# Kernel tuning notes

Measured on AMD Instinct MI355X. Metric: run time of the kernel, lower is better.

## Reference

```python
"""One inference step of a hybrid streaming encoder trunk (DEPTH layers, Hymba-style parallel head groups).

Per layer (sandwich RMSNorm around every sub-layer, post-norm output added to the residual):
  h = RMSNorm_pre(x); z = h @ w_in  (ONE combined projection, columns partitioned:
      [q_A | k_A | v_A | forget_A | q_B | k_B | v_B])
  group A (8 heads x 64): forgetting attention (FoX), per-frame causal, logit += C[t]-C[s],
      C = cumsum log sigmoid(w_f.x + b_f); swept in 128-query blocks; no other positional code.
  group B (8 heads x 64): chunked attention over own chunk + previous 8 chunks (CHUNK=64) with a
      learned per-head relative-position bias indexed by clipped distance t-s.
  per-group RMSNorm on each head-group output, concat, ONE output projection w_out.
  x += RMSNorm_post(mix);  x += RMSNorm_post(SwiGLU(RMSNorm_pre(x))).

Inputs:
  x_prompt (BATCH, SEQ, D_MODEL)         first chunks of new streams, positions 0..SEQ-1
  x_sample (DEC_BATCH, DEC_SEQ, D_MODEL) next frames of running streams, positions PAST_LEN..
  cache_a_k, cache_a_v (DEPTH, DEC_BATCH, PAST_LEN, N_HEADS_A, HEAD_DIM)   FoX K/V rows
  cache_a_logf        (DEPTH, DEC_BATCH, PAST_LEN, N_HEADS_A)              FoX log-forget per row/head
  cache_b_k, cache_b_v (DEPTH, DEC_BATCH, min(8*CHUNK, PAST_LEN), N_HEADS_B, HEAD_DIM)  chunk-band K/V
  weights with a leading DEPTH axis.
Output tuple:
  y_prompt (BATCH, SEQ, D_MODEL), y_sample (DEC_BATCH, DEC_SEQ, D_MODEL),
  new_a_k_prompt, new_a_v_prompt (DEPTH, BATCH, SEQ, N_HEADS_A, HEAD_DIM), new_a_logf_prompt (DEPTH, BATCH, SEQ, N_HEADS_A),
  new_b_k_prompt, new_b_v_prompt (DEPTH, BATCH, min(8*CHUNK, SEQ), N_HEADS_B, HEAD_DIM),
  new_a_k_sample, new_a_v_sample (DEPTH, DEC_BATCH, DEC_SEQ, N_HEADS_A, HEAD_DIM), new_a_logf_sample (DEPTH, DEC_BATCH, DEC_SEQ, N_HEADS_A),
  new_b_k_sample, new_b_v_sample (DEPTH, DEC_BATCH, DEC_SEQ, N_HEADS_B, HEAD_DIM)
"""
import functools
import jax, jax.numpy as jnp
from jax import lax

D_MODEL = 1024
BATCH = 16
SEQ = 2048
DEPTH = 1
DEC_BATCH = 8
DEC_SEQ = 16
PAST_LEN = 1024

CHUNK = 64
HEAD_DIM = 64
N_HEADS_A = 8
N_HEADS_B = 8
WIDTH_A = N_HEADS_A * HEAD_DIM
WIDTH_B = N_HEADS_B * HEAD_DIM
MIX_WIDTH = WIDTH_A + WIDTH_B
Q_BLOCK = 128
LEFT_CHUNKS = 8
LEFT_REACH = LEFT_CHUNKS * CHUNK
BAND = LEFT_REACH + CHUNK
REL_CLIP = 128
D_FF = -(-(8 * D_MODEL) // (3 * 256)) * 256
D_IN = 3 * WIDTH_A + N_HEADS_A + 3 * WIDTH_B
EPS = 1e-6
SCALE = HEAD_DIM ** -0.5


def rmsnorm(x, g):
    xf = x.astype(jnp.float32)
    y = xf * lax.rsqrt(jnp.mean(xf * xf, axis=-1, keepdims=True) + EPS)
    return (y * g.astype(jnp.float32)).astype(x.dtype)


def project_in(h, w_in, b_forget):
    z = h @ w_in
    splits = [WIDTH_A, 2 * WIDTH_A, 3 * WIDTH_A, 3 * WIDTH_A + N_HEADS_A,
              3 * WIDTH_A + N_HEADS_A + WIDTH_B, 3 * WIDTH_A + N_HEADS_A + 2 * WIDTH_B]
    qa, ka, va, fa, qb, kb, vb = jnp.split(z, splits, axis=-1)
    heads = lambda t, n: t.reshape(t.shape[:-1] + (n, HEAD_DIM))
    logf = jax.nn.log_sigmoid((fa + b_forget).astype(jnp.float32))
    return (heads(qa, N_HEADS_A), heads(ka, N_HEADS_A), heads(va, N_HEADS_A), logf,
            heads(qb, N_HEADS_B), heads(kb, N_HEADS_B), heads(vb, N_HEADS_B))


def attend(q, k, v, bias, valid):
    s = jnp.einsum('bqhd,bkhd->bhqk', q, k).astype(jnp.float32) * SCALE + bias
    s = jnp.where(valid, s, -jnp.inf)
    p = jax.nn.softmax(s, axis=-1)
    return jnp.einsum('bhqk,bkhd->bqhd', p.astype(v.dtype), v)


def rel_bias_matrix(rel_bias, dist):
    idx = jnp.clip(dist, -REL_CLIP, REL_CLIP) + REL_CLIP
    return rel_bias[:, idx].astype(jnp.float32)


def fox_prompt(q, k, v, logf):
    b, s = q.shape[0], q.shape[1]
    nb = s // Q_BLOCK
    c = jnp.cumsum(logf, axis=1).transpose(0, 2, 1)
    q_blocks = q.reshape(b, nb, Q_BLOCK, N_HEADS_A, HEAD_DIM).transpose(1, 0, 2, 3, 4)
    c_blocks = c.reshape(b, N_HEADS_A, nb, Q_BLOCK).transpose(2, 0, 1, 3)
    spos = jnp.arange(s)

    def one_block(args):
        qb_, cq, blk = args
        tpos = blk * Q_BLOCK + jnp.arange(Q_BLOCK)
        bias = cq[..., :, None] - c[..., None, :]
        valid = spos[None, :] <= tpos[:, None]
        return attend(qb_, k, v, bias, valid)

    out = lax.map(one_block, (q_blocks, c_blocks, jnp.arange(nb)))
    return out.transpose(1, 0, 2, 3, 4).reshape(b, s, N_HEADS_A, HEAD_DIM)


def fox_sample(q, k, v, logf, cache_k, cache_v, cache_logf):
    p_len, t_len = cache_k.shape[1], q.shape[1]
    k_all = jnp.concatenate([cache_k, k], axis=1)
    v_all = jnp.concatenate([cache_v, v], axis=1)
    c = jnp.cumsum(jnp.concatenate([cache_logf.astype(jnp.float32), logf], axis=1), axis=1)
    c = c.transpose(0, 2, 1)
    bias = c[..., p_len:, None] - c[..., None, :]
    valid = jnp.arange(p_len + t_len)[None, :] <= (p_len + jnp.arange(t_len))[:, None]
    return attend(q, k_all, v_all, bias, valid)


def band_prompt(q, k, v, rel_bias):
    b, s = q.shape[0], q.shape[1]
    nc = s // CHUNK
    pad = ((0, 0), (LEFT_REACH, 0), (0, 0), (0, 0))
    kp, vp = jnp.pad(k, pad), jnp.pad(v, pad)
    i = jnp.arange(CHUNK)
    j = jnp.arange(BAND)
    bias = rel_bias_matrix(rel_bias, i[:, None] + LEFT_REACH - j[None, :])

    def one_chunk(ci):
        start = ci * CHUNK
        qc = lax.dynamic_slice_in_dim(q, start, CHUNK, axis=1)
        kband = lax.dynamic_slice_in_dim(kp, start, BAND, axis=1)
        vband = lax.dynamic_slice_in_dim(vp, start, BAND, axis=1)
        valid = (start + j - LEFT_REACH) >= 0
        return attend(qc, kband, vband, bias, valid[None, :])

    out = lax.map(one_chunk, jnp.arange(nc))
    return out.transpose(1, 0, 2, 3, 4).reshape(b, s, N_HEADS_B, HEAD_DIM)


def band_sample(q, k, v, rel_bias, cache_k, cache_v):
    l_len, t_len = cache_k.shape[1], q.shape[1]
    k_all = jnp.concatenate([cache_k, k], axis=1)
    v_all = jnp.concatenate([cache_v, v], axis=1)
    dist = jnp.arange(t_len)[:, None] + l_len - jnp.arange(l_len + t_len)[None, :]
    bias = rel_bias_matrix(rel_bias, dist)
    return attend(q, k_all, v_all, bias, True)


def trunk_layer(x, fox_fn, band_fn, norm_mix_pre, w_in, b_forget, gain_out_a, gain_out_b,
                w_out, norm_mix_post, norm_ffn_pre, w_gate, w_up, w_down, norm_ffn_post):
    h = rmsnorm(x, norm_mix_pre)
    qa, ka, va, logf, qb, kb, vb = project_in(h, w_in, b_forget)
    oa = fox_fn(qa, ka, va, logf)
    ob = band_fn(qb, kb, vb)
    oa = rmsnorm(oa.reshape(oa.shape[:-2] + (WIDTH_A,)), gain_out_a)
    ob = rmsnorm(ob.reshape(ob.shape[:-2] + (WIDTH_B,)), gain_out_b)
    mix = jnp.concatenate([oa, ob], axis=-1) @ w_out
    x = x + rmsnorm(mix, norm_mix_post)
    hf = rmsnorm(x, norm_ffn_pre)
    ff = (jax.nn.silu(hf @ w_gate) * (hf @ w_up)) @ w_down
    x = x + rmsnorm(ff, norm_ffn_post)
    return x, (ka, va, logf, kb, vb)


def setup_inputs(seed: int = 0) -> dict:
    key = jax.random.key(seed)
    ks = jax.random.split(key, 20)
    nrm = jax.random.normal
    f32 = jnp.float32
    b_len = min(LEFT_REACH, PAST_LEN)
    gain = lambda k, n: 1.0 + 0.05 * nrm(k, (DEPTH, n), f32)
    return {
        "x_prompt": nrm(ks[0], (BATCH, SEQ, D_MODEL), f32),
        "x_sample": nrm(ks[1], (DEC_BATCH, DEC_SEQ, D_MODEL), f32),
        "cache_a_k": nrm(ks[2], (DEPTH, DEC_BATCH, PAST_LEN, N_HEADS_A, HEAD_DIM), f32),
        "cache_a_v": nrm(ks[3], (DEPTH, DEC_BATCH, PAST_LEN, N_HEADS_A, HEAD_DIM), f32),
        "cache_a_logf": jax.nn.log_sigmoid(4.0 + nrm(ks[4], (DEPTH, DEC_BATCH, PAST_LEN, N_HEADS_A), f32)),
        "cache_b_k": nrm(ks[5], (DEPTH, DEC_BATCH, b_len, N_HEADS_B, HEAD_DIM), f32),
        "cache_b_v": nrm(ks[6], (DEPTH, DEC_BATCH, b_len, N_HEADS_B, HEAD_DIM), f32),
        "norm_mix_pre": gain(ks[7], D_MODEL),
        "w_in": nrm(ks[8], (DEPTH, D_MODEL, D_IN), f32) * D_MODEL ** -0.5,
        "b_forget": 4.0 + 0.5 * nrm(ks[9], (DEPTH, N_HEADS_A), f32),
        "rel_bias": 0.1 * nrm(ks[10], (DEPTH, N_HEADS_B, 2 * REL_CLIP + 1), f32),
        "gain_out_a": gain(ks[11], WIDTH_A),
        "gain_out_b": gain(ks[12], WIDTH_B),
        "w_out": nrm(ks[13], (DEPTH, MIX_WIDTH, D_MODEL), f32) * MIX_WIDTH ** -0.5,
        "norm_mix_post": gain(ks[14], D_MODEL),
        "norm_ffn_pre": gain(ks[15], D_MODEL),
        "w_gate": nrm(ks[16], (DEPTH, D_MODEL, D_FF), f32) * D_MODEL ** -0.5,
        "w_up": nrm(ks[17], (DEPTH, D_MODEL, D_FF), f32) * D_MODEL ** -0.5,
        "w_down": nrm(ks[18], (DEPTH, D_FF, D_MODEL), f32) * D_FF ** -0.5,
        "norm_ffn_post": gain(ks[19], D_MODEL),
    }


def reference(x_prompt, x_sample, cache_a_k, cache_a_v, cache_a_logf, cache_b_k, cache_b_v,
              norm_mix_pre, w_in, b_forget, rel_bias, gain_out_a, gain_out_b, w_out,
              norm_mix_post, norm_ffn_pre, w_gate, w_up, w_down, norm_ffn_post):
    xp, xs = x_prompt, x_sample
    keep = min(LEFT_REACH, x_prompt.shape[1])
    pa_k, pa_v, pa_f, pb_k, pb_v = [], [], [], [], []
    sa_k, sa_v, sa_f, sb_k, sb_v = [], [], [], [], []
    for l in range(DEPTH):
        weights = (norm_mix_pre[l], w_in[l], b_forget[l], gain_out_a[l], gain_out_b[l], w_out[l],
                   norm_mix_post[l], norm_ffn_pre[l], w_gate[l], w_up[l], w_down[l], norm_ffn_post[l])
        xp, (ka, va, lf, kb, vb) = trunk_layer(
            xp, fox_prompt, functools.partial(band_prompt, rel_bias=rel_bias[l]), *weights)
        pa_k.append(ka); pa_v.append(va); pa_f.append(lf)
        pb_k.append(kb[:, kb.shape[1] - keep:]); pb_v.append(vb[:, vb.shape[1] - keep:])
        xs, (ka, va, lf, kb, vb) = trunk_layer(
            xs,
            functools.partial(fox_sample, cache_k=cache_a_k[l], cache_v=cache_a_v[l], cache_logf=cache_a_logf[l]),
            functools.partial(band_sample, rel_bias=rel_bias[l], cache_k=cache_b_k[l], cache_v=cache_b_v[l]),
            *weights)
        sa_k.append(ka); sa_v.append(va); sa_f.append(lf); sb_k.append(kb); sb_v.append(vb)
    st = jnp.stack
    return (xp, xs, st(pa_k), st(pa_v), st(pa_f), st(pb_k), st(pb_v),
            st(sa_k), st(sa_v), st(sa_f), st(sb_k), st(sb_v))
```

## Files before the change

kernel.hip:

```cpp
#include <hip/hip_runtime.h>
#include <hip/hip_cooperative_groups.h>
#include <hip/hip_bf16.h>
#include <cstdio>
#include <cstdint>
#include <cmath>
namespace cg = cooperative_groups;

constexpr int DMODEL = 1024, NB = 16, SEQ = 2048, MP = NB * SEQ  , SBATCH = 8, STOK = 16, MS = SBATCH * STOK  ;
constexpr int MTOT = MP + MS  , MPAD = 33024  , PAST = 1024, BLEN = 512;
constexpr int DFF = 2816, DIN = 3080, NQKV = 3072, NGU = 2 * DFF;
constexpr float EPS = 1e-6f, LOG2E = 1.4426950408889634f;
constexpr float C2 = 0.125f * 1.4426950408889634f;
constexpr size_t O_Y = 0, O_AKP = 33685504, O_AVP = 50462720, O_LFP = 67239936, O_BKP = 67502080, O_BVP = 71696384,
                 O_AKS = 75890688, O_AVS = 75956224, O_LFS = 76021760, O_BKS = 76022784, O_BVS = 76088320, O_END = 76153856;
namespace pg8 {
#define PG8_LAS __attribute__((address_space(3)))
typedef unsigned short bf16_t;
typedef short bf16x8 __attribute__((ext_vector_type(8)));
typedef float f32x4 __attribute__((ext_vector_type(4)));
typedef unsigned u32x4 __attribute__((ext_vector_type(4)));
constexpr int BM = 256, BK = 64, HALF = 128, HTB = HALF * BK * 2  , STAGE_BYTES = 8 * HTB, NXCD = 8, WGM = 8;

__host__ __device__ __forceinline__ int lds_byte(int r, int c) { const int st = (r >> 4) * 2 + (c >> 5), rr = r & 15, cc = c & 31, ob = rr * 64 + cc * 2; return st * 1024 + (ob ^ (((ob >> 9) & 1) << 5)); }
__host__ __device__ __forceinline__ void stage_rc(int b, int& R, int& C) { const int st = b / 1024, sb = b % 1024, swz = sb ^ (((sb >> 9) & 1) << 5); R = (st >> 1) * 16 + swz / 64; C = (st & 1) * 32 + (swz % 64) / 2; }
// ... 441 lines not shown
  float rli[16];
  #pragma unroll
  for(int r=0;r<16;++r)rli[r]=__builtin_amdgcn_rcpf(wsf[32+crow(r,hi)]);
  bf16*Ow=O+(rowbase+q0+wid*QBLK)*DMO+h*D;
  { bf16*stg=(bf16*)(shm+LDS_OST)+wid*2048;
    #pragma unroll
    for(int r=0;r<16;++r){const int orow=crow(r,hi);
      #pragma unroll
      for(int d0=0;d0<2;++d0)stg[orow*64+d0*32+r32]=__float2bfloat16(o[d0][r]*rli[r]);}
    asm volatile("s_waitcnt lgkmcnt(0)":::"memory");
    #pragma unroll
    for(int i=0;i<4;++i){const int row=i*8+(lane>>3),ch=lane&7; const u32x4 v=*(const u32x4*)(stg+row*64+ch*8); ATTN_STORE16(Ow+(long)row*DMO+ch*8,v);
      if(!NOSSQ){float sq=0.f;
      #pragma unroll
      for(int e=0;e<4;++e){const float lo_=__uint_as_float(v[e]<<16),hi_=__uint_as_float(v[e]&0xffff0000u);sq+=lo_*lo_+hi_*hi_;}
      sq+=__shfl_xor(sq,1);sq+=__shfl_xor(sq,2);sq+=__shfl_xor(sq,4);
      if(ch==0)SSQ[(rowbase+q0+wid*QBLK+row)*16+hidx]=sq;}} }
  asm volatile("s_waitcnt lgkmcnt(0)\n\ts_barrier":::"memory");
  #undef DMA_K
  #undef DMA_V
  #undef POST
  #undef CMASK
  #undef START
  #undef RESC
  #undef ROT
}
constexpr int ATTN_LDS_BYTES=LDS_TOTAL;
#undef SBAR
#undef WAIT_BAR
}
constexpr int NWAVES = 8;
constexpr size_t MiB = 1u << 20;
constexpr size_t WS_WIN = 2 * MiB, WS_WOUT = 8 * MiB, WS_WGU = 10 * MiB, WS_WDN = 21 * MiB;
constexpr size_t WS_CBP = 28 * MiB, WS_CBS = 29 * MiB, WS_TAB = 29 * MiB + 512 * 1024, WS_SSQ = 30 * MiB;
constexpr size_t WS_CTL = 0, WS_MIXS = 32 * MiB + 256 * 1024;
constexpr size_t WS_XN = 33 * MiB;
constexpr size_t WS_XN2 = 98 * MiB;
constexpr size_t WS_QKV = 163 * MiB;
constexpr size_t WS_FF = 357 * MiB;
constexpr size_t WS_END = 487 * MiB;
static_assert(WS_XN + (size_t)MPAD * 1024 * 2 <= WS_XN2 && WS_XN2 + (size_t)MPAD * 1024 * 2 <= WS_QKV && WS_QKV + (size_t)MPAD * 3072 * 2 <= WS_FF && WS_FF + (size_t)MPAD * 1024 * 4 <= WS_END, "ws map");
static_assert(WS_SSQ + (size_t)MPAD * 16 * 4 <= WS_XN && WS_WDN + (size_t)1024 * DFF * 2 <= WS_CBP && WS_WGU + (size_t)NGU * 1024 * 2 <= WS_WDN, "ws map 2");
constexpr int RING_BYTES = 131072, TAB_OFF = RING_BYTES  , LDS_BYTES = 147456;

#define LAS __attribute__((address_space(3)))
typedef unsigned short bf16;
typedef unsigned v4u __attribute__((ext_vector_type(4)));
typedef float f32x4 __attribute__((ext_vector_type(4)));
__device__ __forceinline__ unsigned f2bf(float f) { unsigned u = __builtin_bit_cast(unsigned, f); return (u + 0x7fffu + ((u >> 16) & 1u)) >> 16; }
__device__ __forceinline__ unsigned pk2(float lo, float hi) { return f2bf(lo) | (f2bf(hi) << 16); }
__device__ __forceinline__ float bf2f(bf16 b) { return __uint_as_float((unsigned)b << 16); }
__device__ __forceinline__ float wave_sum(float v) {
#pragma unroll
    for (int o = 1; o < 64; o <<= 1) v += __shfl_xor(v, o);
    return v;
}
__device__ __forceinline__ float wave_max(float v) {
#pragma unroll
    for (int o = 1; o < 64; o <<= 1) v = fmaxf(v, __shfl_xor(v, o));
    return v;
}

#ifndef PH
#define PH 255
#endif
#ifndef DUP
#define DUP 0
#endif
#ifndef AM
#define AM 7
#endif
#define XB_TMO      128
#define XB_XCNT(j)  (256  + 64 * (j))
#define XB_XSUB(j)  (1280 + 64 * (j))
#define XB_XGEN(j)  (2304 + 64 * (j))
#define XB_TOP      3328
#define XB_TOPGEN   3392
#define XCD_BAR_WORDS 3456
#define XB_SPIN_CAP (1u << 18)

__device__ __forceinline__ unsigned xb_ld(unsigned* p)              { return __hip_atomic_load(p, __ATOMIC_RELAXED, __HIP_MEMORY_SCOPE_AGENT); }
__device__ __forceinline__ unsigned xb_add(unsigned* p, unsigned v) { return __hip_atomic_fetch_add(p, v, __ATOMIC_RELAXED, __HIP_MEMORY_SCOPE_AGENT); }
__device__ __forceinline__ unsigned xb_xcc_id() { return (unsigned)__builtin_amdgcn_s_getreg((3 << 11) | 20) & 0xFu; }
#define XB_SPIN(cond, bar) do { unsigned _sp = 0; while (cond) { __builtin_amdgcn_s_sleep(1); \
    if ((++_sp & 255u) == 0u) { if (xb_ld(&(bar)[XB_TMO])) break; if (_sp > XB_SPIN_CAP) { atomicAdd(&(bar)[XB_TMO], 1u); break; } } } } while (0)

struct XcdBarrier {
    unsigned* bar; unsigned x;
    volatile LAS unsigned* st;
};

__device__ __forceinline__ XcdBarrier xcd_barrier_post(unsigned* bar, volatile LAS unsigned* st) {
    XcdBarrier b; b.bar = bar; b.x = xb_xcc_id(); b.st = st;
    if (threadIdx.x == 0) (void)xb_add(&bar[XB_XCNT(b.x)], 1u);
    return b;
}
__device__ __forceinline__ void xcd_barrier_complete(unsigned* bar, unsigned x, unsigned& nloc, unsigned& nx) {
    const unsigned G = gridDim.x * gridDim.y * gridDim.z;
    unsigned sum, cnt, mine, sp = 0u;
    for (;;) {
        sum = 0u; cnt = 0u; mine = 0u;
#pragma unroll
        for (unsigned j = 0; j < 16; ++j) { const unsigned c = xb_ld(&bar[XB_XCNT(j)]); sum += c; cnt += (c > 0u) ? 1u : 0u; mine = (j == x) ? c : mine; }
        if (sum == G) break;
        __builtin_amdgcn_s_sleep(1);
        if ((++sp & 255u) == 0u) { if (xb_ld(&bar[XB_TMO])) break; if (sp > XB_SPIN_CAP) { atomicAdd(&bar[XB_TMO], 1u); break; } }
    }
    nloc = mine > 0u ? mine : 1u; nx = cnt > 0u ? cnt : 1u;
}

__device__ __forceinline__ void xcd_barrier(const XcdBarrier& b) {
    asm volatile("s_waitcnt vmcnt(0)" ::: "memory");
    __syncthreads();
    if (threadIdx.x == 0) {
        unsigned* bar = b.bar;
        __builtin_amdgcn_s_waitcnt(0);
        unsigned nloc = b.st[0], nx = b.st[1];
        if (nloc == 0u) { xcd_barrier_complete(bar, b.x, nloc, nx); b.st[0] = nloc; b.st[1] = nx; }
        const unsigned old = xb_add(&bar[XB_XSUB(b.x)], 1u);
        const unsigned gen = old / nloc;
        if (old + 1u == (gen + 1u) * nloc) {
            __builtin_amdgcn_fence(__ATOMIC_RELEASE, "agent");
            asm volatile("s_waitcnt vmcnt(0)" ::: "memory");
            const unsigned og = xb_add(&bar[XB_TOP], 1u);
            const unsigned tg = og / nx;
            if (og + 1u == (tg + 1u) * nx) xb_add(&bar[XB_TOPGEN], 1u);
            else XB_SPIN(xb_ld(&bar[XB_TOPGEN]) == tg, bar);
            __builtin_amdgcn_fence(__ATOMIC_ACQUIRE, "agent");
            xb_add(&bar[XB_XGEN(b.x)], 1u);
            asm volatile("s_waitcnt vmcnt(0)" ::: "memory");
        } else {
            XB_SPIN(xb_ld(&bar[XB_XGEN(b.x)]) == gen, bar);
            __builtin_amdgcn_fence(__ATOMIC_ACQUIRE, "agent");
            asm volatile("s_waitcnt vmcnt(0)" ::: "memory");
        }
    }
    __syncthreads();
}

struct Args { const float* in[20]; float* out; unsigned char* ws; };

__device__ __forceinline__ void p0_transpose_item(const float* src, int ldw, bf16* dst, int Kd, const float* kscale, LAS float* scr, int lane) {
#pragma unroll 8
    for (int i = 0; i < 32; ++i) { const int kk = 2 * i + (lane >> 5); float v = src[(size_t)kk * ldw + (lane & 31)]; if (kscale) v *= kscale[kk]; scr[kk * 33 + (lane & 31)] = v; }
    asm volatile("s_waitcnt lgkmcnt(0)" ::: "memory");
    const int c = lane & 7;
#pragma unroll
    for (int j = 0; j < 4; ++j) { const int n = (lane >> 3) + 8 * j; const LAS float* s = scr + (8 * c) * 33 + n;
        v4u o; o.x = pk2(s[0 * 33], s[1 * 33]); o.y = pk2(s[2 * 33], s[3 * 33]); o.z = pk2(s[4 * 33], s[5 * 33]); o.w = pk2(s[6 * 33], s[7 * 33]);
        *(v4u*)(dst + (size_t)n * Kd + 8 * c) = o; }
    asm volatile("s_waitcnt lgkmcnt(0)" ::: "memory");
}

__device__ __forceinline__ void sample_attn_item(const Args& a, unsigned char* ws, LAS unsigned char* lds, int item) {
    int tid_ = threadIdx.x; asm volatile("" : "+v"(tid_)); const int tid = tid_, lane = tid & 63, wave = __builtin_amdgcn_readfirstlane(tid >> 6);
    const int type = item >> 6, s = (item >> 3) & 7, h = item & 7;
    const int ncache = type ? BLEN : PAST, nk = ncache + STOK;
    const float* Kc = (type ? a.in[5] : a.in[2]) + (size_t)s * ncache * 512 + h * 64;
    const float* Vc = (type ? a.in[6] : a.in[3]) + (size_t)s * ncache * 512 + h * 64;
    const float* Kn = a.out + (type ? O_BKS : O_AKS) + (size_t)s * STOK * 512 + h * 64;
    const float* Vn = a.out + (type ? O_BVS : O_AVS) + (size_t)s * STOK * 512 + h * 64;
    const bf16* QKV = (const bf16*)(ws + WS_QKV);
    bf16* O = (bf16*)(ws + WS_XN);
    float* SSQ = (float*)(ws + WS_SSQ);
    const float* cbg = type ? (const float*)(ws + WS_TAB) + h * 2048 : (const float*)(ws + WS_CBS) + (size_t)(s * 8 + h) * 1040;
    LAS float* QL = (LAS float*)lds;
    LAS float* SC = (LAS float*)(lds + 4096);
    constexpr int SCP = 1088;
    for (int e = tid; e < 1024; e += 512) { const int i = e >> 6, d = e & 63; QL[e] = bf2f(QKV[(size_t)(MP + s * STOK + i) * NQKV + (type ? 1536 : 0) + h * 64 + d]); }
    __syncthreads();
    const int i0 = 2 * wave, i1 = i0 + 1;
    float m0 = -INFINITY, m1 = -INFINITY;
    for (int blk = 0; blk * 64 < nk; ++blk) {
        const int j = blk * 64 + lane;
        if (j < nk) {
            const float* kr = j < ncache ? Kc + (size_t)j * 512 : Kn + (size_t)(j - ncache) * 512;
            float s0 = 0.f, s1 = 0.f;
#pragma unroll
            for (int d = 0; d < 64; d += 4) { const f32x4 kv = *(const f32x4*)(kr + d); const f32x4 qa = *(const LAS f32x4*)(QL + i0 * 64 + d), qb = *(const LAS f32x4*)(QL + i1 * 64 + d);
                s0 += kv[0] * qa[0] + kv[1] * qa[1] + kv[2] * qa[2] + kv[3] * qa[3]; s1 += kv[0] * qb[0] + kv[1] * qb[1] + kv[2] * qb[2] + kv[3] * qb[3]; }
            if (type == 0) { const float bb = cbg[j]; s0 += bb; s1 += bb; if (j > ncache + i0) s0 = -INFINITY; if (j > ncache + i1) s1 = -INFINITY; }
            else { int d0 = i0 + BLEN - j; d0 = d0 < -128 ? -128 : (d0 > 128 ? 128 : d0); int d1 = i1 + BLEN - j; d1 = d1 < -128 ? -128 : (d1 > 128 ? 128 : d1); s0 += cbg[d0 + 128]; s1 += cbg[d1 + 128]; }
            SC[i0 * SCP + j] = s0; SC[i1 * SCP + j] = s1; m0 = fmaxf(m0, s0); m1 = fmaxf(m1, s1);
        }
    }
    m0 = wave_max(m0); m1 = wave_max(m1);
    float l0 = 0.f, l1 = 0.f;
    for (int blk = 0; blk * 64 < nk; ++blk) { const int j = blk * 64 + lane;
        if (j < nk) { const float p0 = __builtin_amdgcn_exp2f(SC[i0 * SCP + j] - m0), p1 = __builtin_amdgcn_exp2f(SC[i1 * SCP + j] - m1); SC[i0 * SCP + j] = p0; SC[i1 * SCP + j] = p1; l0 += p0; l1 += p1; } }
    l0 = wave_sum(l0); l1 = wave_sum(l1);
    __syncthreads();
    float o0 = 0.f, o1 = 0.f;
    for (int j = 0; j < nk; j += 4) {
        const float* vr = j < ncache ? Vc + (size_t)j * 512 : Vn + (size_t)(j - ncache) * 512;
        const f32x4 pa = *(const LAS f32x4*)(SC + i0 * SCP + j), pb = *(const LAS f32x4*)(SC + i1 * SCP + j);
        const float v0 = vr[lane], v1 = vr[512 + lane], v2 = vr[1024 + lane], v3 = vr[1536 + lane];
        o0 += pa[0] * v0 + pa[1] * v1 + pa[2] * v2 + pa[3] * v3; o1 += pb[0] * v0 + pb[1] * v1 + pb[2] * v2 + pb[3] * v3;
    }
    o0 /= l0; o1 /= l1;
    const unsigned b0 = f2bf(o0), b1 = f2bf(o1);
    const size_t r0 = (size_t)(MP + s * STOK + i0), r1 = r0 + 1;
    O[r0 * 1024 + type * 512 + h * 64 + lane] = (bf16)b0; O[r1 * 1024 + type * 512 + h * 64 + lane] = (bf16)b1;
    const float f0 = __uint_as_float(b0 << 16), f1 = __uint_as_float(b1 << 16);
    const float q0 = wave_sum(f0 * f0), q1 = wave_sum(f1 * f1);
    if (lane == 0) { SSQ[r0 * 16 + type * 8 + h] = q0; SSQ[r1 * 16 + type * 8 + h] = q1; }
    __syncthreads();
}


__device__ __forceinline__ void rowpass_mix(const float* mixrow, const float* xrow, float* yrow, bf16* xn2row, const f32x4 (&g1)[4], const f32x4 (&g2)[4], int lane) {
    const f32x4* mr = (const f32x4*)mixrow + lane; const f32x4* xr = (const f32x4*)xrow + lane;
    f32x4 v[4], x[4]; float ss = 0.f;
#pragma unroll
    for (int j = 0; j < 4; ++j) { v[j] = mr[64 * j]; x[j] = xr[64 * j]; ss += (v[j][0] * v[j][0] + v[j][1] * v[j][1]) + (v[j][2] * v[j][2] + v[j][3] * v[j][3]); }
    const float rstd = 1.0f / sqrtf(wave_sum(ss) * (1.f / 1024.f) + EPS);
    float s2 = 0.f; f32x4* yr = (f32x4*)yrow + lane;
#pragma unroll
    for (int j = 0; j < 4; ++j) { x[j] = x[j] + v[j] * rstd * g1[j]; yr[64 * j] = x[j]; s2 += (x[j][0] * x[j][0] + x[j][1] * x[j][1]) + (x[j][2] * x[j][2] + x[j][3] * x[j][3]); }
    const float r2 = 1.0f / sqrtf(wave_sum(s2) * (1.f / 1024.f) + EPS);
    unsigned long long* o8 = (unsigned long long*)xn2row + lane;
#pragma unroll
    for (int j = 0; j < 4; ++j) { const f32x4 t = x[j] * r2 * g2[j]; o8[64 * j] = (unsigned long long)pk2(t[0], t[1]) | ((unsigned long long)pk2(t[2], t[3]) << 32); }
}
__device__ __forceinline__ void rowpass_ff(const float* ffrow, float* yrow, const f32x4 (&g3)[4], int lane) {
    const f32x4* fr = (const f32x4*)ffrow + lane; f32x4* yr = (f32x4*)yrow + lane;
    f32x4 v[4], x[4]; float ss = 0.f;
#pragma unroll
    for (int j = 0; j < 4; ++j) { v[j] = fr[64 * j]; x[j] = yr[64 * j]; ss += (v[j][0] * v[j][0] + v[j][1] * v[j][1]) + (v[j][2] * v[j][2] + v[j][3] * v[j][3]); }
    const float rstd = 1.0f / sqrtf(wave_sum(ss) * (1.f / 1024.f) + EPS);
#pragma unroll
    for (int j = 0; j < 4; ++j) yr[64 * j] = x[j] + v[j] * rstd * g3[j];
}

typedef short bf16x8v __attribute__((ext_vector_type(8)));
template <int U> __device__ __forceinline__ void skinny_k(const bf16* Arow, const bf16* B0row, const bf16* B1row, int ksteps, f32x4& acc0, f32x4& acc1) {
    const bf16x8v* ap = (const bf16x8v*)Arow; const bf16x8v* b0p = (const bf16x8v*)B0row; const bf16x8v* b1p = (const bf16x8v*)B1row;
    for (int k0 = 0; k0 < ksteps; k0 += U) {
        bf16x8v av[U], b0[U], b1[U];
#pragma unroll
        for (int u = 0; u < U; ++u) { av[u] = ap[4 * (k0 + u)]; b0[u] = b0p[4 * (k0 + u)]; b1[u] = b1p[4 * (k0 + u)]; }
#pragma unroll
        for (int u = 0; u < U; ++u) { acc0 = __builtin_amdgcn_mfma_f32_16x16x32_bf16(b0[u], av[u], acc0, 0, 0, 0); acc1 = __builtin_amdgcn_mfma_f32_16x16x32_bf16(b1[u], av[u], acc1, 0, 0, 0); }
    }
}
__device__ __forceinline__ void slab_rendezvous(unsigned* cnt, unsigned total, int tid) {
    __threadfence(); __syncthreads();
    if (tid == 0) { __hip_atomic_fetch_add(cnt, 1u, __ATOMIC_RELAXED, __HIP_MEMORY_SCOPE_AGENT);
        unsigned spins = 0; while (__hip_atomic_load(cnt, __ATOMIC_RELAXED, __HIP_MEMORY_SCOPE_AGENT) < total && ++spins < (1u << 22)) __builtin_amdgcn_s_sleep(2); }
    __syncthreads(); __threadfence();
}
#define SK_TID() int tid_ = threadIdx.x; asm volatile("" : "+v"(tid_)); const int tid = tid_, lane = tid & 63, wave = __builtin_amdgcn_readfirstlane(tid >> 6), fr = lane & 15, fq = lane >> 4, row = 16 * wave + fr; (void)tid
__device__ __forceinline__ void s1_slab(int j, const bf16* XN, const bf16* Win_t, bf16* QKV, float* out) {
    SK_TID();
    f32x4 acc[2] = {(f32x4){0.f, 0.f, 0.f, 0.f}, (f32x4){0.f, 0.f, 0.f, 0.f}};
    skinny_k<16>(XN + (size_t)(MP + row) * 1024 + 8 * fq, Win_t + (size_t)(32 * j + fr) * 1024 + 8 * fq, Win_t + (size_t)(32 * j + 16 + fr) * 1024 + 8 * fq, 32, acc[0], acc[1]);
    const int type = (32 * j) >> 9; const float sc = (type == 0 || type == 3) ? C2 : 1.f;
    float* fb = (type == 1) ? out + O_AKS : (type == 2) ? out + O_AVS : (type == 4) ? out + O_BKS : (type == 5) ? out + O_BVS : nullptr;
#pragma unroll
    for (int f = 0; f < 2; ++f) { const int col = 32 * j + 16 * f + 4 * fq; const f32x4 v = acc[f];
        if (fb) *(f32x4*)(fb + (size_t)row * 512 + (col & 511)) = v;
        *(unsigned long long*)(QKV + (size_t)(MP + row) * NQKV + col) = (unsigned long long)pk2(v[0] * sc, v[1] * sc) | ((unsigned long long)pk2(v[2] * sc, v[3] * sc) << 32); }
}
__device__ __forceinline__ void s3_slab(int j, const bf16* O, const bf16* Wout_t, const float* SSQ, float* MIXS) {
    SK_TID();
    const f32x4* sp = (const f32x4*)(SSQ + (size_t)(MP + row) * 16); const f32x4 s0 = sp[0], s1 = sp[1], s2 = sp[2], s3 = sp[3];
    const float qa = ((s0[0] + s0[1]) + (s0[2] + s0[3])) + ((s1[0] + s1[1]) + (s1[2] + s1[3])), qb = ((s2[0] + s2[1]) + (s2[2] + s2[3])) + ((s3[0] + s3[1]) + (s3[2] + s3[3]));
    const float ra = 1.0f / sqrtf(qa * (1.f / 512.f) + EPS), rb = 1.0f / sqrtf(qb * (1.f / 512.f) + EPS);
    f32x4 acc[2] = {(f32x4){0.f, 0.f, 0.f, 0.f}, (f32x4){0.f, 0.f, 0.f, 0.f}};
    const bf16* ar = O + (size_t)(MP + row) * 1024 + 8 * fq; const bf16* b0 = Wout_t + (size_t)(32 * j + fr) * 1024 + 8 * fq; const bf16* b1 = b0 + 16 * 1024;
    skinny_k<16>(ar, b0, b1, 16, acc[0], acc[1]);
    const float rr = ra / rb; acc[0] = acc[0] * rr; acc[1] = acc[1] * rr;
    skinny_k<16>(ar + 512, b0 + 512, b1 + 512, 16, acc[0], acc[1]);
#pragma unroll
    for (int f = 0; f < 2; ++f) *(f32x4*)(MIXS + (size_t)row * 1024 + 32 * j + 16 * f + 4 * fq) = acc[f] * rb;
}
__device__ __forceinline__ void s4_slab(int j, const bf16* XN2, const bf16* Wgu_t, bf16* H) {
    SK_TID();
    const int g0 = 256 * ((16 * j) >> 7) + ((16 * j) & 127);
    f32x4 acc[2] = {(f32x4){0.f, 0.f, 0.f, 0.f}, (f32x4){0.f, 0.f, 0.f, 0.f}};
    skinny_k<16>(XN2 + (size_t)(MP + row) * 1024 + 8 * fq, Wgu_t + (size_t)(g0 + fr) * 1024 + 8 * fq, Wgu_t + (size_t)(g0 + 128 + fr) * 1024 + 8 * fq, 32, acc[0], acc[1]);
    float hv[4];
#pragma unroll
    for (int e = 0; e < 4; ++e) { const float g = acc[0][e], up = acc[1][e]; hv[e] = g * up * __builtin_amdgcn_rcpf(1.0f + __builtin_amdgcn_exp2f(-g * LOG2E)); }
    *(unsigned long long*)(H + (size_t)(MP + row) * DFF + 16 * j + 4 * fq) = (unsigned long long)pk2(hv[0], hv[1]) | ((unsigned long long)pk2(hv[2], hv[3]) << 32);
}
__device__ __forceinline__ void s5_slab(int j, const bf16* H, const bf16* Wdn_t, float* FFS) {
    SK_TID();
    f32x4 acc[2] = {(f32x4){0.f, 0.f, 0.f, 0.f}, (f32x4){0.f, 0.f, 0.f, 0.f}};
    skinny_k<11>(H + (size_t)(MP + row) * DFF + 8 * fq, Wdn_t + (size_t)(32 * j + fr) * DFF + 8 * fq, Wdn_t + (size_t)(32 * j + 16 + fr) * DFF + 8 * fq, DFF / 32, acc[0], acc[1]);
#pragma unroll
    for (int f = 0; f < 2; ++f) *(f32x4*)(FFS + (size_t)row * 1024 + 32 * j + 16 * f + 4 * fq) = acc[f];
}

__global__ void __launch_bounds__(NWAVES * 64, 2) fwd_megakernel(Args a) {
    extern __shared__ __attribute__((aligned(16))) unsigned char lds_raw[];
    cg::grid_group grid = cg::this_grid();
    LAS unsigned char* lds = (LAS unsigned char*)lds_raw;
#define FRESH_TID() int tid_ = threadIdx.x; asm volatile("" : "+v"(tid_)); const int tid = tid_, lane = tid & 63, wave = __builtin_amdgcn_readfirstlane(tid >> 6); const int gw = vcu * NWAVES + wave; (void)lane; (void)gw
    const int G = gridDim.x, bx = blockIdx.x;
    const int vcu = (G % 8 == 0) ? (bx % 8) * (G / 8) + bx / 8 : bx;
    unsigned char* ws = a.ws;
    const float* xp = a.in[0]; const float* xs = a.in[1];
    bf16* Win_t = (bf16*)(ws + WS_WIN); bf16* Wout_t = (bf16*)(ws + WS_WOUT); bf16* Wgu_t = (bf16*)(ws + WS_WGU); bf16* Wdn_t = (bf16*)(ws + WS_WDN);
    bf16* XN = (bf16*)(ws + WS_XN); bf16* XN2 = (bf16*)(ws + WS_XN2); bf16* QKV = (bf16*)(ws + WS_QKV); bf16* HB = (bf16*)(ws + WS_QKV);
    float* MIX = (float*)(ws + WS_QKV); float* FF = (float*)(ws + WS_FF); float* SSQ = (float*)(ws + WS_SSQ);
    float* CBP = (float*)(ws + WS_CBP); float* CBS = (float*)(ws + WS_CBS); float* TAB = (float*)(ws + WS_TAB);
    float* Y = a.out + O_Y; float* MIXS = (float*)(ws + WS_MIXS); unsigned* ctl = (unsigned*)(ws + WS_CTL); LAS unsigned* lflag = (LAS unsigned*)(lds + TAB_OFF + 2048);
    const int NGW = G * NWAVES;
    volatile LAS unsigned* bst = (volatile LAS unsigned*)(lds + TAB_OFF + 4096);
    if (threadIdx.x < 2) bst[threadIdx.x] = 0u;
    __syncthreads();
    const XcdBarrier bar = xcd_barrier_post(ctl + 4096, bst);
    if (gridDim.y == 12345u) grid.sync();

#if PH & 1
    for (int rep_ = 0; rep_ < ((DUP & 1) ? 2 : 1); ++rep_) {
        FRESH_TID();
        LAS float* scr = (LAS float*)(lds + wave * 16384);
        constexpr int I_IN = 16 * 96, I_OUT = 16 * 32, I_G = 16 * 88, I_D = 44 * 32, NITEMS = I_IN + I_OUT + 2 * I_G + I_D;
        for (int it = gw; it < NITEMS; it += NGW) {
            int r = it;
            if (r < I_IN) { const int kb = r / 96, nb = r % 96, n0 = nb * 32, sc0 = n0 < 1536 ? n0 : n0 + 8;
                p0_transpose_item(a.in[8] + (size_t)(kb * 64) * DIN + sc0, DIN, Win_t + (size_t)n0 * 1024 + kb * 64, 1024, nullptr, scr, lane); continue; } r -= I_IN;
            if (r < I_OUT) { const int kb = r / 32, nb = r % 32, k0 = kb * 64; const float* ks = (k0 < 512 ? a.in[11] + k0 : a.in[12] + (k0 - 512));
                p0_transpose_item(a.in[13] + (size_t)k0 * 1024 + nb * 32, 1024, Wout_t + (size_t)(nb * 32) * 1024 + k0, 1024, ks, scr, lane); continue; } r -= I_OUT;
            if (r < 2 * I_G) { const int up = r >= I_G; if (up) r -= I_G; const int kb = r / 88, nb = r % 88, n0 = nb * 32, drow = 256 * (n0 / 128) + (up ? 128 : 0) + (n0 % 128);
                p0_transpose_item((up ? a.in[17] : a.in[16]) + (size_t)(kb * 64) * DFF + n0, DFF, Wgu_t + (size_t)drow * 1024 + kb * 64, 1024, nullptr, scr, lane); continue; } r -= 2 * I_G;
            { const int kb = r / 32, nb = r % 32;
                p0_transpose_item(a.in[18] + (size_t)(kb * 64) * 1024 + nb * 32, 1024, Wdn_t + (size_t)(nb * 32) * DFF + kb * 64, DFF, nullptr, scr, lane); }
        }
        {
            float wf[16][8];
#pragma unroll
            for (int j = 0; j < 4; ++j)
#pragma unroll
                for (int e = 0; e < 4; ++e) { const int k = 256 * j + 4 * lane + e; const f32x4* p = (const f32x4*)(a.in[8] + (size_t)k * DIN + 1536); const f32x4 u0 = p[0], u1 = p[1];
                    wf[4 * j + e][0] = u0[0]; wf[4 * j + e][1] = u0[1]; wf[4 * j + e][2] = u0[2]; wf[4 * j + e][3] = u0[3]; wf[4 * j + e][4] = u1[0]; wf[4 * j + e][5] = u1[1]; wf[4 * j + e][6] = u1[2]; wf[4 * j + e][7] = u1[3]; }
            f32x4 gv[4];
#pragma unroll
            for (int j = 0; j < 4; ++j) gv[j] = ((const f32x4*)a.in[7])[64 * j + lane];
            const float bfv = a.in[9][lane & 7];
            for (int m = gw; m < MTOT; m += NGW) {
                const f32x4* xr = (const f32x4*)(m < MP ? xp + (size_t)m * 1024 : xs + (size_t)(m - MP) * 1024) + lane;
                f32x4 v[4]; float ss = 0.f;
#pragma unroll
                for (int j = 0; j < 4; ++j) { v[j] = xr[64 * j]; ss += (v[j][0] * v[j][0] + v[j][1] * v[j][1]) + (v[j][2] * v[j][2] + v[j][3] * v[j][3]); }
                const float rstd = 1.0f / sqrtf(wave_sum(ss) * (1.f / 1024.f) + EPS);
                float z[8];
#pragma unroll
                for (int c = 0; c < 8; ++c) z[c] = 0.f;
                unsigned long long* o8 = (unsigned long long*)(XN + (size_t)m * 1024) + lane;
#pragma unroll
                for (int j = 0; j < 4; ++j) { v[j] = v[j] * rstd * gv[j];
                    o8[64 * j] = (unsigned long long)pk2(v[j][0], v[j][1]) | ((unsigned long long)pk2(v[j][2], v[j][3]) << 32);
#pragma unroll
                    for (int e = 0; e < 4; ++e)
#pragma unroll
                        for (int c = 0; c < 8; ++c) z[c] += v[j][e] * wf[4 * j + e][c]; }
#pragma unroll
                for (int c = 0; c < 8; ++c) z[c] = wave_sum(z[c]);
                float zz = z[0];
#pragma unroll
                for (int c = 1; c < 8; ++c) zz = (lane == c) ? z[c] : zz;
                if (lane < 8) { const float t = zz + bfv; const float lf = fminf(t, 0.f) - log1pf(expf(-fabsf(t)));
                    if (m < MP) a.out[O_LFP + (size_t)m * 8 + lane] = lf; else a.out[O_LFS + (size_t)(m - MP) * 8 + lane] = lf; }
            }
        }
        for (int i = bx * 512 + tid; i < (MPAD - MTOT) * 1024 * 2 / 16; i += G * 512) ((v4u*)(XN + (size_t)MTOT * 1024))[i] = (v4u){0u, 0u, 0u, 0u};
    }
#endif
    xcd_barrier(bar);

#if PH & 2
    for (int rep_ = 0; rep_ < ((DUP & 2) ? 2 : 1); ++rep_) {
        FRESH_TID();
        if (bx < 192) {
            const bool smp = bx >= 128; const int bb = smp ? (bx - 128) >> 3 : bx >> 3, h = bx & 7; const int n = smp ? PAST + STOK : SEQ;
            float v[4];
#pragma unroll
            for (int e = 0; e < 4; ++e) { const int i = 4 * tid + e; float x = 0.f;
                if (i < n) { if (!smp) x = a.out[O_LFP + ((size_t)bb * SEQ + i) * 8 + h]; else x = i < PAST ? a.in[4][((size_t)bb * PAST + i) * 8 + h] : a.out[O_LFS + ((size_t)bb * STOK + (i - PAST)) * 8 + h]; }
                v[e] = x; }
            v[1] += v[0]; v[2] += v[1]; v[3] += v[2];
            const float tot = v[3]; float sc = tot;
#pragma unroll
            for (int o = 1; o < 64; o <<= 1) { const float t = __shfl_up(sc, o); if (lane >= o) sc += t; }
            LAS float* wt = (LAS float*)lds;
            if (lane == 63) wt[wave] = sc;
            __syncthreads();
            float base = sc - tot;
            for (int w = 0; w < wave; ++w) base += wt[w];
            float* dst = smp ? CBS + (size_t)(bb * 8 + h) * 1040 : CBP + (size_t)(bb * 8 + h) * SEQ;
#pragma unroll
// ... 145 lines not shown
```

Baseline: 1.521 ms.

## Use MFMA for sample-attention scores and split PV across waves

The decode-sample attention item now computes QK^T scores with bf16 MFMA tiles: K rows are loaded as fp32, converted to bf16 in registers, and multi-tile loads are batched ahead of a scheduling barrier. The PV product is restructured so each wave covers a subset of key tiles for all 16 queries, and the partial sums are reduced through LDS. A sched_barrier is also added in the skinny GEMM between its load and MFMA phases. This targets the scalar per-lane dot products and the long serial V loop, at the cost of rounding K to bf16 and using more registers.

```diff
diff --git a/kernel.hip b/kernel.hip
--- a/kernel.hip
+++ b/kernel.hip
@@ -617,10 +617,12 @@
     asm volatile("s_waitcnt lgkmcnt(0)" ::: "memory");
 }
 
+typedef short bf16x8q __attribute__((ext_vector_type(8)));
+__device__ __forceinline__ bf16x8q cvt8(const f32x4 x, const f32x4 y) { v4u r; r.x = pk2(x[0], x[1]); r.y = pk2(x[2], x[3]); r.z = pk2(y[0], y[1]); r.w = pk2(y[2], y[3]); return __builtin_bit_cast(bf16x8q, r); }
 __device__ __forceinline__ void sample_attn_item(const Args& a, unsigned char* ws, LAS unsigned char* lds, int item) {
-    int tid_ = threadIdx.x; asm volatile("" : "+v"(tid_)); const int tid = tid_, lane = tid & 63, wave = __builtin_amdgcn_readfirstlane(tid >> 6);
+    int tid_ = threadIdx.x; asm volatile("" : "+v"(tid_)); const int tid = tid_, lane = tid & 63, wave = __builtin_amdgcn_readfirstlane(tid >> 6), fr = lane & 15, fq = lane >> 4;
     const int type = item >> 6, s = (item >> 3) & 7, h = item & 7;
-    const int ncache = type ? BLEN : PAST, nk = ncache + STOK;
+    const int ncache = type ? BLEN : PAST, nk = ncache + STOK, ntiles = nk >> 4;
     const float* Kc = (type ? a.in[5] : a.in[2]) + (size_t)s * ncache * 512 + h * 64;
     const float* Vc = (type ? a.in[6] : a.in[3]) + (size_t)s * ncache * 512 + h * 64;
     const float* Kn = a.out + (type ? O_BKS : O_AKS) + (size_t)s * STOK * 512 + h * 64;
@@ -629,49 +631,81 @@
     bf16* O = (bf16*)(ws + WS_XN);
     float* SSQ = (float*)(ws + WS_SSQ);
     const float* cbg = type ? (const float*)(ws + WS_TAB) + h * 2048 : (const float*)(ws + WS_CBS) + (size_t)(s * 8 + h) * 1040;
-    LAS float* QL = (LAS float*)lds;
-    LAS float* SC = (LAS float*)(lds + 4096);
-    constexpr int SCP = 1088;
-    for (int e = tid; e < 1024; e += 512) { const int i = e >> 6, d = e & 63; QL[e] = bf2f(QKV[(size_t)(MP + s * STOK + i) * NQKV + (type ? 1536 : 0) + h * 64 + d]); }
+    constexpr int SCP = 1060;
+    LAS float* SC = (LAS float*)lds;
+    LAS float* LL = (LAS float*)(lds + 16 * SCP * 4);
+    LAS float* OP = (LAS float*)(lds + 16 * SCP * 4 + 256);
+    const bf16* qrow = QKV + (size_t)(MP + s * STOK + fr) * NQKV + (type ? 1536 : 0) + h * 64 + 8 * fq;
+    const bf16x8q qf0 = *(const bf16x8q*)qrow, qf1 = *(const bf16x8q*)(qrow + 32);
+    for (int t0 = wave; t0 < ntiles; t0 += 24) {
+        f32x4 kk[3][4];
+#pragma unroll
+        for (int u = 0; u < 3; ++u) { const int t = t0 + 8 * u, tt = t < ntiles ? t : ntiles - 1, key = 16 * tt + fr;
+            const float* kr = (key < ncache ? Kc + (size_t)key * 512 : Kn + (size_t)(key - ncache) * 512) + 8 * fq;
+            kk[u][0] = *(const f32x4*)kr; kk[u][1] = *(const f32x4*)(kr + 4); kk[u][2] = *(const f32x4*)(kr + 32); kk[u][3] = *(const f32x4*)(kr + 36); }
+        __builtin_amdgcn_sched_barrier(0);
+#pragma unroll
+        for (int u = 0; u < 3; ++u) { const int t = t0 + 8 * u;
+            if (t < ntiles) {
+                f32x4 acc = __builtin_amdgcn_mfma_f32_16x16x32_bf16(cvt8(kk[u][0], kk[u][1]), qf0, (f32x4){0.f, 0.f, 0.f, 0.f}, 0, 0, 0);
+                acc = __builtin_amdgcn_mfma_f32_16x16x32_bf16(cvt8(kk[u][2], kk[u][3]), qf1, acc, 0, 0, 0);
+                const int k0 = 16 * t + 4 * fq;
+                if (type == 0) { const f32x4 bb = *(const f32x4*)(cbg + k0); acc = acc + bb;
+#pragma unroll
+                    for (int e = 0; e < 4; ++e) if (k0 + e > ncache + fr) acc[e] = -INFINITY; }
+                else {
+#pragma unroll
+                    for (int e = 0; e < 4; ++e) { int d = fr + BLEN - (k0 + e); d = d < -128 ? -128 : (d > 128 ? 128 : d); acc[e] += cbg[d + 128]; } }
+                *(LAS f32x4*)(SC + fr * SCP + k0) = acc;
+            } }
+    }
     __syncthreads();
-    const int i0 = 2 * wave, i1 = i0 + 1;
-    float m0 = -INFINITY, m1 = -INFINITY;
-    for (int blk = 0; blk * 64 < nk; ++blk) {
-        const int j = blk * 64 + lane;
-        if (j < nk) {
-            const float* kr = j < ncache ? Kc + (size_t)j * 512 : Kn + (size_t)(j - ncache) * 512;
-            float s0 = 0.f, s1 = 0.f;
-#pragma unroll
-            for (int d = 0; d < 64; d += 4) { const f32x4 kv = *(const f32x4*)(kr + d); const f32x4 qa = *(const LAS f32x4*)(QL + i0 * 64 + d), qb = *(const LAS f32x4*)(QL + i1 * 64 + d);
-                s0 += kv[0] * qa[0] + kv[1] * qa[1] + kv[2] * qa[2] + kv[3] * qa[3]; s1 += kv[0] * qb[0] + kv[1] * qb[1] + kv[2] * qb[2] + kv[3] * qb[3]; }
-            if (type == 0) { const float bb = cbg[j]; s0 += bb; s1 += bb; if (j > ncache + i0) s0 = -INFINITY; if (j > ncache + i1) s1 = -INFINITY; }
-            else { int d0 = i0 + BLEN - j; d0 = d0 < -128 ? -128 : (d0 > 128 ? 128 : d0); int d1 = i1 + BLEN - j; d1 = d1 < -128 ? -128 : (d1 > 128 ? 128 : d1); s0 += cbg[d0 + 128]; s1 += cbg[d1 + 128]; }
-            SC[i0 * SCP + j] = s0; SC[i1 * SCP + j] = s1; m0 = fmaxf(m0, s0); m1 = fmaxf(m1, s1);
-        }
-    }
-    m0 = wave_max(m0); m1 = wave_max(m1);
-    float l0 = 0.f, l1 = 0.f;
-    for (int blk = 0; blk * 64 < nk; ++blk) { const int j = blk * 64 + lane;
-        if (j < nk) { const float p0 = __builtin_amdgcn_exp2f(SC[i0 * SCP + j] - m0), p1 = __builtin_amdgcn_exp2f(SC[i1 * SCP + j] - m1); SC[i0 * SCP + j] = p0; SC[i1 * SCP + j] = p1; l0 += p0; l1 += p1; } }
-    l0 = wave_sum(l0); l1 = wave_sum(l1);
+    {
+        const int i0 = 2 * wave, i1 = i0 + 1;
+        float m0 = -INFINITY, m1 = -INFINITY;
+        for (int j = lane; j < nk; j += 64) { m0 = fmaxf(m0, SC[i0 * SCP + j]); m1 = fmaxf(m1, SC[i1 * SCP + j]); }
+        m0 = wave_max(m0); m1 = wave_max(m1);
+        float l0 = 0.f, l1 = 0.f;
+        for (int j = lane; j < nk; j += 64) { const float p0 = __builtin_amdgcn_exp2f(SC[i0 * SCP + j] - m0), p1 = __builtin_amdgcn_exp2f(SC[i1 * SCP + j] - m1); SC[i0 * SCP + j] = p0; SC[i1 * SCP + j] = p1; l0 += p0; l1 += p1; }
+        l0 = wave_sum(l0); l1 = wave_sum(l1);
+        if (lane == 0) { LL[i0] = l0; LL[i1] = l1; }
+    }
     __syncthreads();
-    float o0 = 0.f, o1 = 0.f;
-    for (int j = 0; j < nk; j += 4) {
-        const float* vr = j < ncache ? Vc + (size_t)j * 512 : Vn + (size_t)(j - ncache) * 512;
-        const f32x4 pa = *(const LAS f32x4*)(SC + i0 * SCP + j), pb = *(const LAS f32x4*)(SC + i1 * SCP + j);
-        const float v0 = vr[lane], v1 = vr[512 + lane], v2 = vr[1024 + lane], v3 = vr[1536 + lane];
-        o0 += pa[0] * v0 + pa[1] * v1 + pa[2] * v2 + pa[3] * v3; o1 += pb[0] * v0 + pb[1] * v1 + pb[2] * v2 + pb[3] * v3;
-    }
-    o0 /= l0; o1 /= l1;
-    const unsigned b0 = f2bf(o0), b1 = f2bf(o1);
-    const size_t r0 = (size_t)(MP + s * STOK + i0), r1 = r0 + 1;
-    O[r0 * 1024 + type * 512 + h * 64 + lane] = (bf16)b0; O[r1 * 1024 + type * 512 + h * 64 + lane] = (bf16)b1;
-    const float f0 = __uint_as_float(b0 << 16), f1 = __uint_as_float(b1 << 16);
-    const float q0 = wave_sum(f0 * f0), q1 = wave_sum(f1 * f1);
-    if (lane == 0) { SSQ[r0 * 16 + type * 8 + h] = q0; SSQ[r1 * 16 + type * 8 + h] = q1; }
+    {
+        float o[16];
+#pragma unroll
+        for (int q = 0; q < 16; ++q) o[q] = 0.f;
+        for (int t0 = wave; t0 < ntiles; t0 += 16) {
+            float vv[2][16];
+#pragma unroll
+            for (int u = 0; u < 2; ++u) { const int t = t0 + 8 * u, tt = t < ntiles ? t : ntiles - 1;
+#pragma unroll
+                for (int k = 0; k < 16; ++k) { const int key = 16 * tt + k; vv[u][k] = (key < ncache ? Vc + (size_t)key * 512 : Vn + (size_t)(key - ncache) * 512)[lane]; } }
+            __builtin_amdgcn_sched_barrier(0);
+#pragma unroll
+            for (int u = 0; u < 2; ++u) { const int t = t0 + 8 * u;
+                if (t < ntiles) {
+#pragma unroll
+                    for (int q = 0; q < 16; ++q) {
+#pragma unroll
+                        for (int g = 0; g < 4; ++g) { const f32x4 p = *(const LAS f32x4*)(SC + q * SCP + 16 * t + 4 * g);
+                            o[q] += p[0] * vv[u][4 * g] + p[1] * vv[u][4 * g + 1] + p[2] * vv[u][4 * g + 2] + p[3] * vv[u][4 * g + 3]; } }
+                } }
+        }
+#pragma unroll
+        for (int q = 0; q < 16; ++q) OP[(wave * 16 + q) * 64 + lane] = o[q];
+    }
     __syncthreads();
-}
-
+#pragma unroll
+    for (int r = 0; r < 2; ++r) { const int q = wave + 8 * r; float sum = 0.f;
+#pragma unroll
+        for (int w = 0; w < 8; ++w) sum += OP[(w * 16 + q) * 64 + lane];
+        const float ov = sum / LL[q]; const unsigned b = f2bf(ov); const size_t row = (size_t)(MP + s * STOK + q);
+        O[row * 1024 + type * 512 + h * 64 + lane] = (bf16)b;
+        const float f = __uint_as_float(b << 16); const float qs = wave_sum(f * f);
+        if (lane == 0) SSQ[row * 16 + type * 8 + h] = qs; }
+    __syncthreads();
+}
 
 __device__ __forceinline__ void rowpass_mix(const float* mixrow, const float* xrow, float* yrow, bf16* xn2row, const f32x4 (&g1)[4], const f32x4 (&g2)[4], int lane) {
     const f32x4* mr = (const f32x4*)mixrow + lane; const f32x4* xr = (const f32x4*)xrow + lane;
@@ -704,6 +738,7 @@
         bf16x8v av[U], b0[U], b1[U];
 #pragma unroll
         for (int u = 0; u < U; ++u) { av[u] = ap[4 * (k0 + u)]; b0[u] = b0p[4 * (k0 + u)]; b1[u] = b1p[4 * (k0 + u)]; }
+        __builtin_amdgcn_sched_barrier(0);
 #pragma unroll
         for (int u = 0; u < U; ++u) { acc0 = __builtin_amdgcn_mfma_f32_16x16x32_bf16(b0[u], av[u], acc0, 0, 0, 0); acc1 = __builtin_amdgcn_mfma_f32_16x16x32_bf16(b1[u], av[u], acc1, 0, 0, 0); }
     }
```

Result: faster. 1.377 ms (-9.5%).
